# Kernel optimization log

Hardware: AMD Instinct MI355X
Metric: run time of the kernel (lower is better)

## Reference

```python
import math
import jax, jax.numpy as jnp
from jax import lax

D_MODEL = 1024
BATCH = 16
SEQ = 2048
DEPTH = 2
DEC_BATCH = 8
DEC_SEQ = 2048

HY_WIDTH = D_MODEL // 2
HY_ORDER = 2
FILT_EMB = 33
FILT_BANDS = (FILT_EMB - 1) // 2
FILT_HIDDEN = 64
DECAY_TARGET = 1e-2
FAST_DECAY_PCT = 0.3
SLOW_DECAY_PCT = 1.5
N_DIR = 2
HEAD_DIM = 64
N_Q_HEADS = (D_MODEL // 2) // HEAD_DIM
N_KV_HEADS = 2
GQA_GROUP = N_Q_HEADS // N_KV_HEADS
WINDOW = 128
BLOCK = 128
ROPE_THETA = 10000.0
ATTN_WIDTH = N_Q_HEADS * HEAD_DIM
KV_WIDTH = N_KV_HEADS * HEAD_DIM
HY_COLS = (HY_ORDER + 1) * HY_WIDTH
IN_COLS = HY_COLS + ATTN_WIDTH + 2 * KV_WIDTH + 2 * D_MODEL
SPLITS = (HY_COLS, HY_COLS + ATTN_WIDTH, HY_COLS + ATTN_WIDTH + KV_WIDTH,
          HY_COLS + ATTN_WIDTH + 2 * KV_WIDTH, HY_COLS + ATTN_WIDTH + 2 * KV_WIDTH + D_MODEL)
PEER_HEADS = 8
N_KEYS = 128
N_EXPERTS = N_KEYS * N_KEYS
PEER_TOPK = 16
PEER_QDIM = 256
PEER_HALF = PEER_QDIM // 2
PEER_CHUNK = 128
EPS = 1e-6


def rmsnorm(x, gain):
    x32 = x.astype(jnp.float32)
    y = x32 * lax.rsqrt(jnp.mean(x32 * x32, axis=-1, keepdims=True) + EPS)
    return y.astype(x.dtype) * gain


def rope(x):
    L = x.shape[1]
    inv = ROPE_THETA ** (-jnp.arange(0, HEAD_DIM, 2, dtype=jnp.float32) / HEAD_DIM)
    ang = jnp.arange(L, dtype=jnp.float32)[:, None] * inv[None, :]
    cos = jnp.cos(ang)[None, :, None, :]
    sin = jnp.sin(ang)[None, :, None, :]
    x32 = x.astype(jnp.float32)
    x1, x2 = x32[..., :HEAD_DIM // 2], x32[..., HEAD_DIM // 2:]
    return jnp.concatenate([x1 * cos - x2 * sin, x2 * cos + x1 * sin], axis=-1).astype(x.dtype)


def implicit_filters(L, w1, b1, freq, w2, b2, w3):
    f32 = jnp.float32
    t = jnp.linspace(0.0, 1.0, L, dtype=f32)[:, None]
    w = 2.0 * math.pi * jnp.arange(L, dtype=f32)[:, None] / L
    bands = jnp.linspace(1e-4, FILT_BANDS - 1, FILT_BANDS, dtype=f32)[None, :]
    z = jnp.concatenate([t, jnp.cos(bands * w), -jnp.sin(bands * w)], axis=-1)
    fr = freq.astype(f32)
    a = jnp.sin(fr * (z @ w1.astype(f32) + b1.astype(f32)))
    a = jnp.sin(fr * (a @ w2.astype(f32) + b2.astype(f32)))
    hf = (a @ w3.astype(f32)).reshape(L, HY_ORDER, N_DIR, HY_WIDTH)
    max_decay = math.log(DECAY_TARGET) / FAST_DECAY_PCT
    min_decay = math.log(DECAY_TARGET) / SLOW_DECAY_PCT
    deltas = jnp.linspace(min_decay, max_decay, HY_WIDTH, dtype=f32)
    hf = hf * jnp.exp(-t * jnp.abs(deltas))[:, None, None, :]
    h_full = jnp.concatenate([hf[:, :, 0], jnp.zeros((1, HY_ORDER, HY_WIDTH), f32), hf[:0:-1, :, 1]], axis=0)
    return jnp.fft.rfft(h_full, axis=0)


def fftconv(u, Hf, bias):
    L = u.shape[1]
    u32 = u.astype(jnp.float32)
    U = jnp.fft.rfft(u32, n=2 * L, axis=1)
    y = jnp.fft.irfft(U * Hf[None], n=2 * L, axis=1)[:, :L]
    return (y + u32 * bias.astype(jnp.float32)).astype(u.dtype)


def window_attention(q, k, v, sink):
    B, L = q.shape[0], q.shape[1]
    nb = L // BLOCK
    qb = q.reshape(B, nb, BLOCK, N_KV_HEADS, GQA_GROUP, HEAD_DIM)
    pad = ((0, 0), (BLOCK, BLOCK), (0, 0), (0, 0))
    kp = jnp.pad(k, pad).reshape(B, nb + 2, BLOCK, N_KV_HEADS, HEAD_DIM)
    vp = jnp.pad(v, pad).reshape(B, nb + 2, BLOCK, N_KV_HEADS, HEAD_DIM)
    kb = jnp.concatenate([kp[:, :-2], kp[:, 1:-1], kp[:, 2:]], axis=2)
    vb = jnp.concatenate([vp[:, :-2], vp[:, 1:-1], vp[:, 2:]], axis=2)
    s = jnp.einsum('bnqkgd,bnjkd->bnkgqj', qb, kb).astype(jnp.float32) * (HEAD_DIM ** -0.5)
    blk = jnp.arange(nb)[:, None, None] * BLOCK
    qpos = blk + jnp.arange(BLOCK)[None, :, None]
    kpos = blk - BLOCK + jnp.arange(3 * BLOCK)[None, None, :]
    valid = (jnp.abs(kpos - qpos) <= WINDOW) & (kpos >= 0) & (kpos < L)
    s = jnp.where(valid[None, :, None, None], s, -jnp.inf)
    sk = sink.astype(jnp.float32).reshape(N_KV_HEADS, GQA_GROUP)[None, None, :, :, None, None]
    m = jnp.maximum(jnp.max(s, axis=-1, keepdims=True), sk)
    p = jnp.exp(s - m)
    p = p / (jnp.sum(p, axis=-1, keepdims=True) + jnp.exp(sk - m))
    o = jnp.einsum('bnkgqj,bnjkd->bnqkgd', p.astype(v.dtype), vb)
    return o.reshape(B, L, ATTN_WIDTH)


def token_mixer(h, w_in, conv_w, conv_b, f_w1, f_b1, f_freq, f_w2, f_b2, f_w3, f_bias,
                q_gain, k_gain, sink, w_pa, w_pb, w_out):
    B, L, _ = h.shape
    z = h @ w_in
    hy, q, k, v, ga, gb = jnp.split(z, SPLITS, axis=-1)
    hp = jnp.pad(hy, ((0, 0), (1, 1), (0, 0)))
    hy = hp[:, :-2] * conv_w[0] + hp[:, 1:-1] * conv_w[1] + hp[:, 2:] * conv_w[2] + conv_b
    v0, x1, x2 = jnp.split(hy, HY_ORDER + 1, axis=-1)
    Hf = implicit_filters(L, f_w1, f_b1, f_freq, f_w2, f_b2, f_w3)
    zz = x1 * fftconv(v0, Hf[:, 0], f_bias[0])
    ya = x2 * fftconv(zz, Hf[:, 1], f_bias[1])
    q = rope(rmsnorm(q.reshape(B, L, N_Q_HEADS, HEAD_DIM), q_gain))
    k = rope(rmsnorm(k.reshape(B, L, N_KV_HEADS, HEAD_DIM), k_gain))
    v = v.reshape(B, L, N_KV_HEADS, HEAD_DIM)
    yb = window_attention(q, k, v, sink)
    merged = jax.nn.sigmoid(ga) * (ya @ w_pa) + jax.nn.sigmoid(gb) * (yb @ w_pb)
    return merged @ w_out


def peer(h, wq, k1, k2, u_tab, v_tab):
    B, L, D = h.shape
    T = B * L
    ht = h.reshape(T, D)
    q = (ht @ wq).reshape(T, PEER_HEADS, PEER_QDIM)
    s1 = jnp.einsum('thd,nd->thn', q[..., :PEER_HALF], k1).astype(jnp.float32)
    s2 = jnp.einsum('thd,nd->thn', q[..., PEER_HALF:], k2).astype(jnp.float32)
    v1, i1 = lax.top_k(s1, PEER_TOPK)
    v2, i2 = lax.top_k(s2, PEER_TOPK)
    cand = (v1[..., :, None] + v2[..., None, :]).reshape(T, PEER_HEADS, PEER_TOPK * PEER_TOPK)
    vs, ic = lax.top_k(cand, PEER_TOPK)
    e1 = jnp.take_along_axis(i1, ic // PEER_TOPK, axis=-1)
    e2 = jnp.take_along_axis(i2, ic % PEER_TOPK, axis=-1)
    idx = e1 * N_KEYS + e2
    g = jax.nn.softmax(vs, axis=-1).astype(h.dtype)
    nc = T // PEER_CHUNK

    def chunk(args):
        xc, ec, gc = args
        a = jnp.einsum('td,thkd->thk', xc, u_tab[ec])
        w = gc * jax.nn.gelu(a, approximate=False)
        return jnp.einsum('thk,thkd->td', w, v_tab[ec])

    y = lax.map(chunk, (ht.reshape(nc, PEER_CHUNK, D),
                        idx.reshape(nc, PEER_CHUNK, PEER_HEADS, PEER_TOPK),
                        g.reshape(nc, PEER_CHUNK, PEER_HEADS, PEER_TOPK)))
    return y.reshape(B, L, D)


def trunk(x, c, w_mod, b_mod, g_norm1, g_norm2, w_in, conv_w, conv_b, f_w1, f_b1, f_freq, f_w2, f_b2, f_w3,
          f_bias, q_gain, k_gain, sink, w_pa, w_pb, w_out, peer_wq, peer_k1, peer_k2, peer_u, peer_v):
    for l in range(DEPTH):
        mod = jax.nn.silu(c) @ w_mod[l] + b_mod[l]
        sh1, sc1, gt1, sh2, sc2, gt2 = [m[:, None, :] for m in jnp.split(mod, 6, axis=-1)]
        h = rmsnorm(x, g_norm1[l]) * (1.0 + sc1) + sh1
        x = x + gt1 * token_mixer(h, w_in[l], conv_w[l], conv_b[l], f_w1[l], f_b1[l], f_freq[l], f_w2[l],
                                  f_b2[l], f_w3[l], f_bias[l], q_gain[l], k_gain[l], sink[l],
                                  w_pa[l], w_pb[l], w_out[l])
        h = rmsnorm(x, g_norm2[l]) * (1.0 + sc2) + sh2
        x = x + gt2 * peer(h, peer_wq[l], peer_k1[l], peer_k2[l], peer_u[l], peer_v[l])
    return x


def setup_inputs(seed: int = 0) -> dict:
    key = jax.random.key(seed)
    ks = iter(jax.random.split(key, 32))
    f32 = jnp.float32

    def nrm(shape, scale):
        return jax.random.normal(next(ks), shape, f32) * scale

    def gain(shape):
        return 1.0 + nrm(shape, 0.02)

    D = D_MODEL
    return {
        'x_prompt': nrm((BATCH, SEQ, D), 1.0),
        'x_sample': nrm((DEC_BATCH, DEC_SEQ, D), 1.0),
        'c_prompt': nrm((BATCH, D), 1.0),
        'c_sample': nrm((DEC_BATCH, D), 1.0),
        'w_mod': nrm((DEPTH, D, 6 * D), 0.5 * D ** -0.5),
        'b_mod': nrm((DEPTH, 6 * D), 0.02),
        'g_norm1': gain((DEPTH, D)),
        'g_norm2': gain((DEPTH, D)),
        'w_in': nrm((DEPTH, D, IN_COLS), D ** -0.5),
        'conv_w': nrm((DEPTH, 3, HY_COLS), 3 ** -0.5),
        'conv_b': nrm((DEPTH, HY_COLS), 0.02),
        'f_w1': nrm((DEPTH, FILT_EMB, FILT_HIDDEN), FILT_EMB ** -0.5),
        'f_b1': nrm((DEPTH, FILT_HIDDEN), 0.02),
        'f_freq': gain((DEPTH, FILT_HIDDEN)),
        'f_w2': nrm((DEPTH, FILT_HIDDEN, FILT_HIDDEN), FILT_HIDDEN ** -0.5),
        'f_b2': nrm((DEPTH, FILT_HIDDEN), 0.02),
        'f_w3': nrm((DEPTH, FILT_HIDDEN, HY_ORDER * N_DIR * HY_WIDTH), 0.02),
        'f_bias': nrm((DEPTH, HY_ORDER, HY_WIDTH), 0.5),
        'q_gain': gain((DEPTH, HEAD_DIM)),
        'k_gain': gain((DEPTH, HEAD_DIM)),
        'sink': nrm((DEPTH, N_Q_HEADS), 0.5),
        'w_pa': nrm((DEPTH, HY_WIDTH, D), HY_WIDTH ** -0.5),
        'w_pb': nrm((DEPTH, ATTN_WIDTH, D), ATTN_WIDTH ** -0.5),
        'w_out': nrm((DEPTH, D, D), D ** -0.5),
        'peer_wq': nrm((DEPTH, D, PEER_HEADS * PEER_QDIM), D ** -0.5),
        'peer_k1': nrm((DEPTH, N_KEYS, PEER_HALF), PEER_HALF ** -0.5),
        'peer_k2': nrm((DEPTH, N_KEYS, PEER_HALF), PEER_HALF ** -0.5),
        'peer_u': nrm((DEPTH, N_EXPERTS, D), D ** -0.5),
        'peer_v': nrm((DEPTH, N_EXPERTS, D), PEER_HEADS ** -0.5),
    }


def reference(x_prompt, x_sample, c_prompt, c_sample, w_mod, b_mod, g_norm1, g_norm2, w_in, conv_w, conv_b,
              f_w1, f_b1, f_freq, f_w2, f_b2, f_w3, f_bias, q_gain, k_gain, sink, w_pa, w_pb, w_out,
              peer_wq, peer_k1, peer_k2, peer_u, peer_v):
    y_prompt = trunk(x_prompt, c_prompt, w_mod, b_mod, g_norm1, g_norm2, w_in, conv_w, conv_b, f_w1, f_b1,
                     f_freq, f_w2, f_b2, f_w3, f_bias, q_gain, k_gain, sink, w_pa, w_pb, w_out,
                     peer_wq, peer_k1, peer_k2, peer_u, peer_v)
    y_sample = trunk(x_sample, c_sample, w_mod, b_mod, g_norm1, g_norm2, w_in, conv_w, conv_b, f_w1, f_b1,
                     f_freq, f_w2, f_b2, f_w3, f_bias, q_gain, k_gain, sink, w_pa, w_pb, w_out,
                     peer_wq, peer_k1, peer_k2, peer_u, peer_v)
    return (y_prompt, y_sample)
```

## Files before the change

### kernel.hip

```cpp
#include <hip/hip_runtime.h>
#include <hip/hip_bf16.h>
#include <hip/hip_cooperative_groups.h>
#include <cstdio>
#include <cstdint>
namespace cg = cooperative_groups;

typedef unsigned short bf16_t;
using bf16x8 = __attribute__((ext_vector_type(8))) short;
using f32x16 = __attribute__((ext_vector_type(16))) float;

constexpr int DM = 1024;
constexpr int NB = 24;
constexpr int SEQ = 2048;
constexpr int NTOK = NB * SEQ;
constexpr int NBP = 16;
constexpr int INC = 4352;
constexpr int HYC = 1536;
constexpr int HYW = 512;
constexpr int QKVC = 768;
constexpr int TM = 192;
constexpr int NTILE = NTOK / TM;
constexpr int NTHR = 512;
constexpr int NEXP = 16384;
constexpr int SMEM_BYTES = 155648;
// ... 350 lines not shown
    p.mod[((size_t)l * NB + b) * 6144 + cc * 64 + c2] = sum;
  }
}

__device__ void p0_filter_item(const Params& p, int l, int tc, char* smem) {
  float* feat = (float*)smem;
  float* a1 = feat + 32 * 33;
  float* a2 = a1 + 32 * 64;
  bf16_t* stage = (bf16_t*)(a2 + 32 * 64);
  const int tid = otid();
  const int t0 = tc * 32;
  __syncthreads();
  for (int e = tid; e < 32 * 33; e += NTHR) {
    int pp = e / 33, f = e % 33;
    int ti = t0 + pp;
    float v;
    if (f == 0) v = (float)ti / (float)(SEQ - 1);
    else {
      int bi = (f - 1) & 15;
      float band = 1e-4f + (float)bi * ((15.f - 1e-4f) / 15.f);
      float wv = 2.0f * 3.14159265358979323846f * (float)ti / (float)SEQ;
      float arg = band * wv;
      v = (f <= 16) ? cosf(arg) : -sinf(arg);
    }
    feat[pp * 33 + f] = v;
  }
  __syncthreads();
  const float* w1 = p.f_w1 + l * 33 * 64; const float* b1 = p.f_b1 + l * 64; const float* fq = p.f_freq + l * 64;
  const float* w2 = p.f_w2 + l * 64 * 64; const float* b2 = p.f_b2 + l * 64;
  for (int e = tid; e < 32 * 64; e += NTHR) {
    int pp = e >> 6, j = e & 63;
    float s = b1[j];
    for (int f = 0; f < 33; ++f) s += feat[pp * 33 + f] * w1[f * 64 + j];
    a1[pp * 64 + j] = sinf(fq[j] * s);
  }
  __syncthreads();
  for (int e = tid; e < 32 * 64; e += NTHR) {
    int pp = e >> 6, j = e & 63;
    float s = b2[j];
    for (int i = 0; i < 64; ++i) s += a1[pp * 64 + i] * w2[i * 64 + j];
    a2[pp * 64 + j] = sinf(fq[j] * s);
  }
  __syncthreads();
  const float* w3 = p.f_w3 + (size_t)l * 64 * 2048;
  const float min_decay = logf(1e-2f) / 1.5f, max_decay = logf(1e-2f) / 0.3f;
  for (int q = 0; q < 4; ++q) {
    const int n = tid + 512 * q;
    const int c = n & 511;
    float wr[64];
#pragma unroll
    for (int i = 0; i < 64; ++i) wr[i] = w3[i * 2048 + n];
    const float delta = fabsf(min_decay + (max_decay - min_decay) * (float)c / 511.f);
    for (int pp = 0; pp < 32; ++pp) {
      float s = 0.f;
#pragma unroll
      for (int i = 0; i < 64; ++i) s += a2[pp * 64 + i] * wr[i];
      float tt = (float)(t0 + pp) / (float)(SEQ - 1);
      s *= __expf(-tt * delta);
      if (t0 + pp == 0 && ((n >> 9) & 1) == 0) s += p.f_bias[(l * 2 + (n >> 10)) * 512 + c];
      stage[n * 32 + pp] = f2bf(s);
    }
  }
  __syncthreads();
  for (int e = tid; e < 2048 * 32; e += NTHR) {
    int n = e >> 5, pp = e & 31;
    int o = n >> 10, d = (n >> 9) & 1, c = n & 511;
    int t = t0 + pp;
    bf16_t* g = p.Gf + ((size_t)((l * 2 + o) * 512 + c)) * 4096;
    if (d == 0) g[2048 - t] = stage[n * 32 + pp];
    else if (t >= 1) g[2048 + t] = stage[n * 32 + pp];
    if (t == 0 && d == 0) g[0] = 0;
  }
}

__device__ void p0_rope_item(const Params& p, int it) {
  int e = it * 512 + otid();
  int pos = e >> 5, i = e & 31;
  float inv = powf(10000.f, -(float)(2 * i) / 64.f);
  float ang = (float)pos * inv;
  p.rope[e * 2 + 0] = cosf(ang);
  p.rope[e * 2 + 1] = sinf(ang);
}

constexpr int P0_TR_PER_LAYER = 16 * 68 + 8 * 16 + 8 * 16 + 16 * 16;
constexpr int P0_N_TR = 2 * P0_TR_PER_LAYER;
constexpr int P0_N_WC = 2 * 16 * 16;
constexpr int P0_N_MOD = 2 * 96;
constexpr int P0_N_FILT = 2 * 64;
constexpr int P0_N_ROPE = 128;
constexpr int P0_TOTAL = P0_N_MOD + P0_N_FILT + P0_N_WC + P0_N_ROPE + P0_N_TR;

__device__ void phase_p0(const Params& p, char* smem) {
  if (blockIdx.x == 0 && threadIdx.x < 32) p.wq[threadIdx.x] = 0u;
  if (blockIdx.x == 0 && threadIdx.x == 64) p.wq[64] = 0u;
  for (int it = blockIdx.x; it < P0_TOTAL; it += gridDim.x) {
    int i = it;
    if (i < P0_N_MOD) { p0_mod_item(p, i / 96, i % 96, smem); continue; }
    i -= P0_N_MOD;
    if (i < P0_N_FILT) { p0_filter_item(p, i / 64, i % 64, smem); continue; }
    i -= P0_N_FILT;
    if (i < P0_N_WC) { p0_wc_item(p, i >> 8, (i >> 4) & 15, i & 15, smem); continue; }
    i -= P0_N_WC;
    if (i < P0_N_ROPE) { p0_rope_item(p, i); continue; }
    i -= P0_N_ROPE;
    {
      int l = i / P0_TR_PER_LAYER, j = i % P0_TR_PER_LAYER;
      if (j < 16 * 68) { p0_transpose_tile(p.w_in + (size_t)l * DM * INC, p.WinT + (size_t)l * INC * DM, DM, INC, j / 68, j % 68, smem); continue; }
      j -= 16 * 68;
      if (j < 128) { p0_transpose_tile(p.w_pa + (size_t)l * HYW * DM, p.WpaT + (size_t)l * DM * HYW, HYW, DM, j / 16, j % 16, smem); continue; }
      j -= 128;
      if (j < 128) { p0_transpose_tile(p.w_pb + (size_t)l * HYW * DM, p.WpbT + (size_t)l * DM * HYW, HYW, DM, j / 16, j % 16, smem); continue; }
      j -= 128;
      p0_transpose_tile(p.w_out + (size_t)l * DM * DM, p.WoutT + (size_t)l * DM * DM, DM, DM, j / 16, j % 16, smem);
    }
  }
}

__device__ void norm_rows(const Params& p, int tile, int l, int which, bool from_inputs, char* smem) {
  float* scl = (float*)smem;
  float* shf = scl + 2048;
  const int tid = otid(), lane = tid & 63, w = tid >> 6;
  const int tok0 = tile * TM;
  const int b0 = tok0 >> 11;
  const float* g = (which ? p.g2 : p.g1) + l * DM;
  __syncthreads();
  for (int e = tid; e < 2048; e += NTHR) {
    int bi = e >> 10, j = e & 1023;
    int b = b0 + bi; if (b > NB - 1) b = NB - 1;
    const float* m = p.mod + ((size_t)l * NB + b) * 6144 + which * 3072;
    scl[e] = g[j] * (1.f + m[1024 + j]);
    shf[e] = m[j];
  }
  __syncthreads();
  for (int r = w; r < TM; r += 8) {
    const int tok = tok0 + r;
    const int bi = (tok >> 11) - b0;
    const float* xr = from_inputs ? xrow_in(p, tok) : (p.out + (size_t)tok * DM);
    float4 v[4];
    float ss = 0.f;
#pragma unroll
    for (int i = 0; i < 4; ++i) {
      v[i] = *(const float4*)(xr + lane * 4 + 256 * i);
      ss += v[i].x * v[i].x + v[i].y * v[i].y + v[i].z * v[i].z + v[i].w * v[i].w;
    }
    ss = wave_sum(ss);
    const float rs = rsqrtf(ss * (1.f / DM) + 1e-6f);
#pragma unroll
    for (int i = 0; i < 4; ++i) {
      const int j = lane * 4 + 256 * i;
      const float4 sc4 = *(const float4*)(scl + bi * 1024 + j);
      const float4 sh4 = *(const float4*)(shf + bi * 1024 + j);
      uint2 o;
      o.x = pack2(v[i].x * rs * sc4.x + sh4.x, v[i].y * rs * sc4.y + sh4.y);
      o.y = pack2(v[i].z * rs * sc4.z + sh4.z, v[i].w * rs * sc4.w + sh4.w);
      *(uint2*)(p.hbuf + (size_t)tok * DM + j) = o;
    }
  }
  __syncthreads();
}

__device__ void phase_c(const Params& p, int tile, int l, bool from_inputs, char* smem) {
  norm_rows(p, tile, l, 0, from_inputs, smem);
  const int tid = otid();
  const int tok0 = tile * TM;
  const bf16_t* A = p.hbuf + (size_t)tok0 * DM;
  const bf16_t* W = p.WinT + (size_t)l * INC * DM;
  float* ct = (float*)smem;
  f32x16 acc[3][2];
#pragma unroll 1
  for (int nt = 0; nt < 9; ++nt) {
    gemm_core2<2>(A, DM, W + (size_t)nt * 256 * DM, DM, DM, smem, acc);
#pragma unroll 1
    for (int half = 0; half < 2; ++half) {
      const int nc = nt * 2 + half;
      if (nc < 12) {
        acc_to_lds_T<2>(acc, ct, half);
        lds_barrier();
#pragma unroll 1
        for (int it = tid; it < 128 * 24; it += NTHR) {
          const int tg = it % 24, nl = it / 24;
          const float4 a = *(const float4*)(ct + nl * LDT + tg * 8), b4 = *(const float4*)(ct + nl * LDT + tg * 8 + 4);
          uint4 o; o.x = pack2(a.x, a.y); o.y = pack2(a.z, a.w); o.z = pack2(b4.x, b4.y); o.w = pack2(b4.z, b4.w);
          const int tok = tok0 + tg * 8;
          const int b = tok >> 11, sq = tok & 2047;
          *(uint4*)(p.zT + ((size_t)b * HYC + nc * 128 + nl) * SEQ + sq) = o;
        }
      } else {
        acc_to_lds<2>(acc, ct, 132, half);
        lds_barrier();
        store_tile_bf16(ct, p.zqkv, QKVC, tok0, nc * 128 - HYC);
      }
      lds_barrier();
    }
  }
}

__device__ __forceinline__ void load_conv8(const bf16_t* __restrict__ zrow, int s0, float w0, float w1, float w2, float cb, float (&o)[8]) {
  uint4 v = *(const uint4*)(zrow + s0);
  float z[10];
  z[0] = (s0 > 0) ? bf2f(zrow[s0 - 1]) : 0.f;
  z[1] = lo2f(v.x); z[2] = hi2f(v.x); z[3] = lo2f(v.y); z[4] = hi2f(v.y);
  z[5] = lo2f(v.z); z[6] = hi2f(v.z); z[7] = lo2f(v.w); z[8] = hi2f(v.w);
  z[9] = (s0 + 8 < SEQ) ? bf2f(zrow[s0 + 8]) : 0.f;
#pragma unroll
  for (int i = 0; i < 8; ++i) o[i] = z[i] * w0 + z[i + 1] * w1 + z[i + 2] * w2 + cb;
}

struct Conv8In { uint4 v; unsigned short l, r; };
__device__ __forceinline__ void conv8_load(const bf16_t* __restrict__ zrow, int s0, Conv8In& c) {
  c.v = *(const uint4*)(zrow + s0);
  c.l = (s0 > 0) ? zrow[s0 - 1] : (unsigned short)0;
  c.r = (s0 + 8 < SEQ) ? zrow[s0 + 8] : (unsigned short)0;
}
__device__ __forceinline__ void conv8_eval(const Conv8In& c, float w0, float w1, float w2, float cb, float (&o)[8]) {
  float z[10];
  z[0] = bf2f(c.l);
  z[1] = lo2f(c.v.x); z[2] = hi2f(c.v.x); z[3] = lo2f(c.v.y); z[4] = hi2f(c.v.y);
  z[5] = lo2f(c.v.z); z[6] = hi2f(c.v.z); z[7] = lo2f(c.v.w); z[8] = hi2f(c.v.w);
  z[9] = bf2f(c.r);
#pragma unroll
  for (int i = 0; i < 8; ++i) o[i] = z[i] * w0 + z[i + 1] * w1 + z[i + 2] * w2 + cb;
}

typedef short s16x4 __attribute__((ext_vector_type(4)));
__device__ __forceinline__ s16x4 tr_read4(const bf16_t* lds_ptr) {
  return __builtin_amdgcn_ds_read_tr16_b64_v4i16((__attribute__((address_space(3))) s16x4*)(lds_ptr));
}

constexpr int HY_GS_ELEMS = 4112;
constexpr int HY_US_ROWS = 2072;
__device__ __forceinline__ void hyena_load_g(const Params& p, int l, int o, int c, bf16_t* Gs, int tid) {
  const bf16_t* g = p.Gf + ((size_t)((l * 2 + o) * 512 + c)) * 4096;
  *(uint4*)(Gs + 8 + tid * 8) = *(const uint4*)(g + tid * 8);
  if (tid == 0) { unsigned z = 0; asm volatile("" : "+v"(z)); const uint4 z4 = make_uint4(z, z, z, z); *(uint4*)Gs = z4; *(uint4*)(Gs + 4104) = z4; }
}

__device__ __forceinline__ void hyena_kloop(const bf16_t* Gs, const bf16_t* us, int rho, int lane, f32x16 (&acc)[8]) {
#pragma unroll
// ... 243 lines not shown
      const float corr = __expf(mrun[nt] - mnew);
      mrun[nt] = mnew;
      float psum = 0.f;
#pragma unroll
      for (int r = 0; r < 16; ++r) { S[r] = __expf(S[r] - mnew); psum += S[r]; }
      lsum[nt] = lsum[nt] * corr + psum;
#pragma unroll
      for (int dm = 0; dm < 2; ++dm)
#pragma unroll
        for (int r = 0; r < 16; ++r) O[dm][nt][r] *= corr;
#pragma unroll
      for (int s2 = 0; s2 < 2; ++s2)
#pragma unroll
        for (int j = 0; j < 8; ++j) pf[nt][s2][j] = (short)f2bf(S[8 * s2 + j]);
    }
#pragma unroll
    for (int dm = 0; dm < 2; ++dm)
#pragma unroll
      for (int s2 = 0; s2 < 2; ++s2) {
        const bf16_t* vp = vbase + (32 * kt + 16 * s2) * VS + 32 * dm;
        const s16x4 v0 = tr_read4(vp);
        const s16x4 v1 = tr_read4(vp + 8 * VS);
        bf16x8 vf;
        vf[0] = v0[0]; vf[1] = v0[1]; vf[2] = v0[2]; vf[3] = v0[3];
        vf[4] = v1[0]; vf[5] = v1[1]; vf[6] = v1[2]; vf[7] = v1[3];
#pragma unroll
        for (int nt = 0; nt < 2; ++nt) O[dm][nt] = __builtin_amdgcn_mfma_f32_32x32x16_bf16(vf, pf[nt][s2], O[dm][nt], 0, 0, 0);
      }
  }
#pragma unroll
  for (int nt = 0; nt < 2; ++nt) {
    const float ltot = lsum[nt] + __shfl_xor(lsum[nt], 32, 64);
    const float inv = 1.f / ltot;
    const int qpos = Q0 + 32 * nt + n;
    bf16_t* yo = p.yb + ((size_t)(b * SEQ + qpos)) * 512 + head * 64;
#pragma unroll
    for (int dm = 0; dm < 2; ++dm)
#pragma unroll
      for (int g = 0; g < 4; ++g) {
        uint2 o;
        o.x = pack2(O[dm][nt][4 * g + 0] * inv, O[dm][nt][4 * g + 1] * inv);
        o.y = pack2(O[dm][nt][4 * g + 2] * inv, O[dm][nt][4 * g + 3] * inv);
        *(uint2*)(yo + 32 * dm + 8 * g + 4 * hh) = o;
      }
  }
}

typedef float f32x2 __attribute__((ext_vector_type(2)));
__device__ void table_item(const Params& p, int l, int it) {
  const int tid = otid();
  const int lane = tid & 63, w = tid >> 6;
  const int which = it >> 9, r0 = (it & 511) * 32 + w * 4;
  const float* src = (which ? p.peer_v : p.peer_u) + (size_t)l * NEXP * DM;
  unsigned char* dst = which ? p.tabV8 : p.tabU8;
  float* sc = which ? p.sclV : p.sclU;
  float4 v[4][4];
#pragma unroll
  for (int rr = 0; rr < 4; ++rr)
#pragma unroll
    for (int i = 0; i < 4; ++i) v[rr][i] = *(const float4*)(src + (size_t)(r0 + rr) * DM + lane * 4 + 256 * i);
#pragma unroll
  for (int rr = 0; rr < 4; ++rr) {
    const int e = r0 + rr;
    float mx = 0.f;
#pragma unroll
    for (int i = 0; i < 4; ++i)
      mx = fmaxf(mx, fmaxf(fmaxf(fabsf(v[rr][i].x), fabsf(v[rr][i].y)), fmaxf(fabsf(v[rr][i].z), fabsf(v[rr][i].w))));
#pragma unroll
    for (int m = 32; m >= 1; m >>= 1) mx = fmaxf(mx, __shfl_xor(mx, m, 64));
    const float scale = (mx > 0.f) ? 440.f / mx : 1.f;
#pragma unroll
    for (int i = 0; i < 4; ++i) {
      int pk = __builtin_amdgcn_cvt_pk_fp8_f32(v[rr][i].x * scale, v[rr][i].y * scale, 0, false);
      pk = __builtin_amdgcn_cvt_pk_fp8_f32(v[rr][i].z * scale, v[rr][i].w * scale, pk, true);
      const int x = 2 * i + (lane >> 5);
      *(int*)(dst + ((size_t)x * NEXP + e) * 128 + (lane & 31) * 4) = pk;
    }
    if (lane == 0) sc[e] = (mx > 0.f) ? mx * (1.f / 440.f) : 1.f;
  }
}

constexpr int DE_N_HY = 512, DE_N_AT = 768, DE_N_TB = 1024;
__device__ void phase_de(const Params& p, int l, char* smem) {
  for (int it = blockIdx.x; it < DE_N_HY + DE_N_AT + DE_N_TB; it += gridDim.x) {
    if (it < DE_N_HY) hyena_item(p, l, it, smem);
    else if (it < DE_N_HY + DE_N_AT) attn_item(p, l, it - DE_N_HY, smem);
    else table_item(p, l, it - DE_N_HY - DE_N_AT);
  }
}

__device__ void phase_f(const Params& p, int tile, int l, bool from_inputs, char* smem) {
  const int tid = otid();
  const int tok0 = tile * TM;
#pragma unroll 1
  for (int e = tid; e < TM * 64; e += NTHR) {
    const int r = e % TM, cg8 = e / TM;
    const int tok = tok0 + r, b = tok >> 11, sq = tok & 2047;
    const bf16_t* src = p.yaT + ((size_t)b * HYW + cg8 * 8) * SEQ + sq;
    uint4 o;
    o.x = (unsigned)src[0] | ((unsigned)src[SEQ] << 16);
    o.y = (unsigned)src[2 * SEQ] | ((unsigned)src[3 * SEQ] << 16);
    o.z = (unsigned)src[4 * SEQ] | ((unsigned)src[5 * SEQ] << 16);
    o.w = (unsigned)src[6 * SEQ] | ((unsigned)src[7 * SEQ] << 16);
    *(uint4*)(p.yatok + (size_t)tok * HYW + cg8 * 8) = o;
  }
  __syncthreads();
  const bf16_t* Ah = p.hbuf + (size_t)tok0 * DM;
  const bf16_t* Aya = p.yatok + (size_t)tok0 * HYW;
  const bf16_t* Ayb = p.yb + (size_t)tok0 * HYW;
  const bf16_t* Win = p.WinT + (size_t)l * INC * DM;
  const bf16_t* Wpa = p.WpaT + (size_t)l * DM * HYW;
  const bf16_t* Wpb = p.WpbT + (size_t)l * DM * HYW;
  float* ct = (float*)smem;
  f32x16 acc[3][2];
  unsigned sgp[3][2][8];
#pragma unroll 1
  for (int nc = 0; nc < 8; ++nc) {
    gemm_f1<1>(Ah, Ah, DM, Win + (size_t)(2304 + nc * 128) * DM, Win + (size_t)(3328 + nc * 128) * DM, DM, smem, acc);
#pragma unroll
    for (int mi = 0; mi < 3; ++mi)
#pragma unroll
      for (int ni = 0; ni < 2; ++ni)
#pragma unroll
        for (int q = 0; q < 8; ++q)
          sgp[mi][ni][q] = pack2(__builtin_amdgcn_rcpf(1.f + __expf(-acc[mi][ni][2 * q])), __builtin_amdgcn_rcpf(1.f + __expf(-acc[mi][ni][2 * q + 1])));
    gemm_f1<2>(Aya, Ayb, HYW, Wpa + (size_t)(nc * 128) * HYW, Wpb + (size_t)(nc * 128) * HYW, HYW, smem, acc);
    {
      const int tid_ = otid(); const int lane = tid_ & 63, w = tid_ >> 6, wm = w >> 2, wn = w & 3;
      const int n = wn * 32 + (lane & 31);
#pragma unroll
      for (int mi = 0; mi < 3; ++mi)
#pragma unroll
        for (int q = 0; q < 8; ++q) {
          const float m0 = lo2f(sgp[mi][0][q]) * acc[mi][0][2 * q] + lo2f(sgp[mi][1][q]) * acc[mi][1][2 * q];
          const float m1 = hi2f(sgp[mi][0][q]) * acc[mi][0][2 * q + 1] + hi2f(sgp[mi][1][q]) * acc[mi][1][2 * q + 1];
          ct[ACC_ROW(wm, mi, 2 * q, lane) * 132 + n] = m0;
          ct[ACC_ROW(wm, mi, 2 * q + 1, lane) * 132 + n] = m1;
        }
    }
    lds_barrier();
    store_tile_bf16(ct, p.merged, DM, tok0, nc * 128);
  }
  __syncthreads();
  const bf16_t* Am = p.merged + (size_t)tok0 * DM;
  const bf16_t* Wo = p.WoutT + (size_t)l * DM * DM;
  f32x16 acc2[3][2];
#pragma unroll 1
  for (int nt = 0; nt < 4; ++nt) {
    gemm_core2<2>(Am, DM, Wo + (size_t)(nt * 256) * DM, DM, DM, smem, acc2);
#pragma unroll 1
    for (int half = 0; half < 2; ++half) {
      acc_to_lds<2>(acc2, ct, 132, half);
      lds_barrier();
#pragma unroll 1
      for (int it = tid; it < 192 * 32; it += NTHR) {
        const int c4 = it & 31, r = it >> 5;
        const int tok = tok0 + r, b = tok >> 11;
        const int n = nt * 256 + half * 128 + c4 * 4;
        const float4 a = *(const float4*)(ct + r * 132 + c4 * 4);
        const float4 gt = *(const float4*)(p.mod + ((size_t)l * NB + b) * 6144 + 2048 + n);
        const float* xs = from_inputs ? xrow_in(p, tok) : (p.out + (size_t)tok * DM);
        float4 xo = *(const float4*)(xs + n);
        xo.x += gt.x * a.x; xo.y += gt.y * a.y; xo.z += gt.z * a.z; xo.w += gt.w * a.w;
        *(float4*)(p.out + (size_t)tok * DM + n) = xo;
      }
      lds_barrier();
    }
  }
  __syncthreads();
}

__device__ __forceinline__ void sort16_desc(float (&v)[16]) {
#pragma unroll
  for (int k = 2; k <= 16; k <<= 1)
#pragma unroll
    for (int j = k >> 1; j >= 1; j >>= 1)
#pragma unroll
      for (int i = 0; i < 16; ++i) {
        const int l = i ^ j;
        if (l > i) {
          const float hi = fmaxf(v[i], v[l]), lo = fminf(v[i], v[l]);
          if ((i & k) == 0) { v[i] = hi; v[l] = lo; } else { v[i] = lo; v[l] = hi; }
        }
      }
}
__device__ __forceinline__ void merge16_desc(float (&top)[16], const float (&g)[16]) {
#pragma unroll
  for (int i = 0; i < 16; ++i) top[i] = fmaxf(top[i], g[15 - i]);
#pragma unroll
  for (int j = 8; j >= 1; j >>= 1)
#pragma unroll
    for (int i = 0; i < 16; ++i) {
      const int l = i ^ j;
      if (l > i) { const float hi = fmaxf(top[i], top[l]), lo = fminf(top[i], top[l]); top[i] = hi; top[l] = lo; }
    }
}
__device__ __forceinline__ void topk_insert(float (&key)[16], float kx) {
#pragma unroll
  for (int i = 0; i < 16; ++i) {
    const float hi = fmaxf(key[i], kx);
    kx = fminf(key[i], kx);
    key[i] = hi;
  }
}

__device__ void phase_g(const Params& p, int tile, int l, char* smem) {
  norm_rows(p, tile, l, 1, false, smem);
  const int tid = otid();
  const int tok0 = tile * TM;
  const bf16_t* Ah = p.hbuf + (size_t)tok0 * DM;
  const bf16_t* Wc = p.WcT + (size_t)l * 2048 * DM;
  float* sc = (float*)smem;
  f32x16 acc[3][2];
  float v1k[16], v2k[16];
#pragma unroll
  for (int i = 0; i < 16; ++i) { v1k[i] = 0.f; v2k[i] = 0.f; }
#pragma unroll 1
  for (int ch = 0; ch < 16; ++ch) {
    if ((ch & 1) == 0) gemm_core2<2>(Ah, DM, Wc + (size_t)(ch * 128) * DM, DM, DM, smem, acc);
    acc_to_lds<2>(acc, sc, 129, ch & 1);
    __syncthreads();
    if (tid < TM) {
      float key[16];
      const float* row = sc + tid * 129;
#pragma unroll
      for (int i = 0; i < 16; ++i) key[i] = __uint_as_float((__float_as_uint(row[i]) & 0xFFFFFF80u) | (unsigned)i);
      sort16_desc(key);
#pragma unroll 1
      for (int j0 = 16; j0 < 128; j0 += 16) {
        float g[16];
#pragma unroll
        for (int i = 0; i < 16; ++i) g[i] = __uint_as_float((__float_as_uint(row[j0 + i]) & 0xFFFFFF80u) | (unsigned)(j0 + i));
        sort16_desc(g);
        merge16_desc(key, g);
      }
      if ((ch & 1) == 0) {
#pragma unroll
// ... 272 lines not shown
    __builtin_amdgcn_fence(__ATOMIC_ACQUIRE, "agent");
    asm volatile("s_waitcnt vmcnt(0)" ::: "memory");
  }
  __syncthreads();
}

__global__ void __launch_bounds__(NTHR) mega_kernel(Params p) {
  extern __shared__ __attribute__((aligned(16))) char smem[];
  cg::grid_group grid = cg::this_grid();
  unsigned epoch = 0;
  for (int rep = 0; rep < REP_P0; ++rep) phase_p0(p, smem);
  grid.sync();
  for (int l = 0; l < 2; ++l) {
    for (int rep = 0; rep < REP_C; ++rep)
    for (int tile = blockIdx.x; tile < NTILE; tile += gridDim.x) phase_c(p, tile, l, l == 0, smem);
    grid_bar(p.wq + 64, epoch);
    for (int rep = 0; rep < REP_DE; ++rep) phase_de(p, l, smem);
    grid_bar(p.wq + 64, epoch);
    for (int tile = blockIdx.x; tile < NTILE; tile += gridDim.x) {
      phase_f(p, tile, l, l == 0, smem);
      for (int rep = 0; rep < REP_G; ++rep) phase_g(p, tile, l, smem);
    }
    grid_bar(p.wq + 64, epoch);
    phase_i1(p, 2 * l, smem);
    grid_bar(p.wq + 64, epoch);
    phase_w(p);
    grid_bar(p.wq + 64, epoch);
    phase_i2(p, l, 2 * l + 1, smem);
    if (l == 0) grid_bar(p.wq + 64, epoch);
  }
}

extern "C" void kernel_launch(void* const* d_in, const int* in_sizes, int n_in, void* d_out, int out_size, void* d_ws,
                              size_t ws_size, hipStream_t stream) {
  Params p{};
  const float* const* in = (const float* const*)d_in;
  p.x_prompt = in[0]; p.x_sample = in[1]; p.c_prompt = in[2]; p.c_sample = in[3]; p.w_mod = in[4]; p.b_mod = in[5];
  p.g1 = in[6]; p.g2 = in[7]; p.w_in = in[8]; p.conv_w = in[9]; p.conv_b = in[10]; p.f_w1 = in[11]; p.f_b1 = in[12];
  p.f_freq = in[13]; p.f_w2 = in[14]; p.f_b2 = in[15]; p.f_w3 = in[16]; p.f_bias = in[17]; p.q_gain = in[18];
  p.k_gain = in[19]; p.sink = in[20]; p.w_pa = in[21]; p.w_pb = in[22]; p.w_out = in[23]; p.peer_wq = in[24];
  p.peer_k1 = in[25]; p.peer_k2 = in[26]; p.peer_u = in[27]; p.peer_v = in[28];
  p.out = (float*)d_out;
  char* ws = (char*)d_ws;
  size_t off = 0;
  auto carve = [&](size_t bytes) { char* r = ws + off; off += (bytes + 255) & ~(size_t)255; return r; };
  p.WinT = (bf16_t*)carve((size_t)2 * INC * DM * 2);
  p.WpaT = (bf16_t*)carve((size_t)2 * DM * HYW * 2);
  p.WpbT = (bf16_t*)carve((size_t)2 * DM * HYW * 2);
  p.WoutT = (bf16_t*)carve((size_t)2 * DM * DM * 2);
  p.WcT = (bf16_t*)carve((size_t)2 * 2048 * DM * 2);
  p.Gf = (bf16_t*)carve((size_t)2 * 2 * 512 * 4096 * 2);
  p.mod = (float*)carve((size_t)2 * NB * 6144 * 4);
  p.rope = (float*)carve((size_t)SEQ * 64 * 4);
  p.tabU8 = (unsigned char*)carve((size_t)NEXP * DM);
  p.tabV8 = (unsigned char*)carve((size_t)NEXP * DM);
  p.sclU = (float*)carve((size_t)NEXP * 4);
  p.sclV = (float*)carve((size_t)NEXP * 4);
  p.wq = (unsigned*)carve(1024);
  p.zT = (bf16_t*)carve((size_t)NB * HYC * SEQ * 2);
  p.yaT = (bf16_t*)carve((size_t)NTOK * HYW * 2);
  p.yb = (bf16_t*)carve((size_t)NTOK * HYW * 2);
  p.zqkv = (bf16_t*)carve((size_t)NTOK * QKVC * 2);
  p.hbuf = (bf16_t*)carve((size_t)NTOK * DM * 2);
  p.merged = p.zT;
  p.yatok = p.zT + (size_t)NTOK * DM;
  p.apart = (float*)p.zT;
  p.pidx = (unsigned short*)p.zqkv;
  p.pg = (float*)(p.zqkv + (size_t)NTOK * 128);
  p.pgu = p.pg + (size_t)NTOK * 128;
  p.wbuf = (bf16_t*)(p.pgu + (size_t)NTOK * 128);
  if (off > ws_size) fprintf(stderr, "workspace too small: need %zu have %zu\n", off, ws_size);

  static int grid_blocks = 0;
  if (!grid_blocks) {
    int dev = 0, cus = 0, per_cu = 0;
    hipGetDevice(&dev);
    hipDeviceGetAttribute(&cus, hipDeviceAttributeMultiprocessorCount, dev);
    hipFuncSetAttribute((const void*)mega_kernel, hipFuncAttributeMaxDynamicSharedMemorySize, SMEM_BYTES);
    hipOccupancyMaxActiveBlocksPerMultiprocessor(&per_cu, mega_kernel, NTHR, SMEM_BYTES);
    if (per_cu < 1) per_cu = 1;
    grid_blocks = cus * 1;
    if (grid_blocks > NTILE) grid_blocks = NTILE;
  }
  void* args[] = {&p};
  hipError_t e = hipLaunchCooperativeKernel((const void*)mega_kernel, dim3(grid_blocks), dim3(NTHR), args, SMEM_BYTES, stream);
  if (e != hipSuccess) fprintf(stderr, "cooperative launch failed: %s (grid %d)\n", hipGetErrorString(e), grid_blocks);
}
```

Measured before the change: 6.527 ms.

## Defer layer-1 weight prep into phase DE with atomic work queues and unroll loops

Splits the prologue so only layer-0 weight transposes and small precompute run up front. The layer-1 transposes and the wc items are appended to the layer-0 DE phase, and both phases now take work from a global atomic counter instead of a static stride, to balance uneven items. The counters are zeroed each call with a memset. norm_rows is restructured so each wave loads four rows at once for more memory-level parallelism, and two gather/epilogue loops are unrolled. The risks are contention on the atomics, an extra barrier per item, and a reliance on the wq slot layout and on the memset running before the launch.

```diff
diff --git a/kernel.hip b/kernel.hip
--- a/kernel.hip
+++ b/kernel.hip
@@ -456,38 +456,49 @@
   p.rope[e * 2 + 1] = sinf(ang);
 }
 
-constexpr int P0_TR_PER_LAYER = 16 * 68 + 8 * 16 + 8 * 16 + 16 * 16;
-constexpr int P0_N_TR = 2 * P0_TR_PER_LAYER;
-constexpr int P0_N_WC = 2 * 16 * 16;
+__device__ __forceinline__ int next_item(unsigned* cnt, char* smem) {
+  int* sh = (int*)(smem + SMEM_BYTES - 16);
+  __syncthreads();
+  if (threadIdx.x == 0) *sh = (int)atomicAdd(cnt, 1u);
+  __syncthreads();
+  return *sh;
+}
+
 constexpr int P0_N_MOD = 2 * 96;
 constexpr int P0_N_FILT = 2 * 64;
 constexpr int P0_N_ROPE = 128;
-constexpr int P0_TOTAL = P0_N_MOD + P0_N_FILT + P0_N_WC + P0_N_ROPE + P0_N_TR;
-
+constexpr int P0_N_WIN = 16 * 68;
+constexpr int P0A_TOTAL = P0_N_FILT + P0_N_MOD + P0_N_ROPE + P0_N_WIN;
+constexpr int P0_N_WC = 2 * 16 * 16;
+constexpr int P0_N_SMALL = 8 * 16 + 8 * 16 + 16 * 16;
+constexpr int P0B_TOTAL = P0_N_WC + P0_N_WIN + 2 * P0_N_SMALL;
+
+__device__ __forceinline__ void p0_win_tile(const Params& p, int l, int j, char* smem) {
+  p0_transpose_tile(p.w_in + (size_t)l * DM * INC, p.WinT + (size_t)l * INC * DM, DM, INC, j / 68, j % 68, smem);
+}
+__device__ void p0a_item(const Params& p, int i, char* smem) {
+  if (i < P0_N_FILT) { p0_filter_item(p, i / 64, i % 64, smem); return; }
+  i -= P0_N_FILT;
+  if (i < P0_N_MOD) { p0_mod_item(p, i / 96, i % 96, smem); return; }
+  i -= P0_N_MOD;
+  if (i < P0_N_ROPE) { p0_rope_item(p, i); return; }
+  i -= P0_N_ROPE;
+  p0_win_tile(p, 0, i, smem);
+}
+__device__ void p0b_item(const Params& p, int i, char* smem) {
+  if (i < P0_N_WC) { p0_wc_item(p, i >> 8, (i >> 4) & 15, i & 15, smem); return; }
+  i -= P0_N_WC;
+  if (i < P0_N_WIN) { p0_win_tile(p, 1, i, smem); return; }
+  i -= P0_N_WIN;
+  const int l = i / P0_N_SMALL; int j = i % P0_N_SMALL;
+  if (j < 128) { p0_transpose_tile(p.w_pa + (size_t)l * HYW * DM, p.WpaT + (size_t)l * DM * HYW, HYW, DM, j / 16, j % 16, smem); return; }
+  j -= 128;
+  if (j < 128) { p0_transpose_tile(p.w_pb + (size_t)l * HYW * DM, p.WpbT + (size_t)l * DM * HYW, HYW, DM, j / 16, j % 16, smem); return; }
+  j -= 128;
+  p0_transpose_tile(p.w_out + (size_t)l * DM * DM, p.WoutT + (size_t)l * DM * DM, DM, DM, j / 16, j % 16, smem);
+}
 __device__ void phase_p0(const Params& p, char* smem) {
-  if (blockIdx.x == 0 && threadIdx.x < 32) p.wq[threadIdx.x] = 0u;
-  if (blockIdx.x == 0 && threadIdx.x == 64) p.wq[64] = 0u;
-  for (int it = blockIdx.x; it < P0_TOTAL; it += gridDim.x) {
-    int i = it;
-    if (i < P0_N_MOD) { p0_mod_item(p, i / 96, i % 96, smem); continue; }
-    i -= P0_N_MOD;
-    if (i < P0_N_FILT) { p0_filter_item(p, i / 64, i % 64, smem); continue; }
-    i -= P0_N_FILT;
-    if (i < P0_N_WC) { p0_wc_item(p, i >> 8, (i >> 4) & 15, i & 15, smem); continue; }
-    i -= P0_N_WC;
-    if (i < P0_N_ROPE) { p0_rope_item(p, i); continue; }
-    i -= P0_N_ROPE;
-    {
-      int l = i / P0_TR_PER_LAYER, j = i % P0_TR_PER_LAYER;
-      if (j < 16 * 68) { p0_transpose_tile(p.w_in + (size_t)l * DM * INC, p.WinT + (size_t)l * INC * DM, DM, INC, j / 68, j % 68, smem); continue; }
-      j -= 16 * 68;
-      if (j < 128) { p0_transpose_tile(p.w_pa + (size_t)l * HYW * DM, p.WpaT + (size_t)l * DM * HYW, HYW, DM, j / 16, j % 16, smem); continue; }
-      j -= 128;
-      if (j < 128) { p0_transpose_tile(p.w_pb + (size_t)l * HYW * DM, p.WpbT + (size_t)l * DM * HYW, HYW, DM, j / 16, j % 16, smem); continue; }
-      j -= 128;
-      p0_transpose_tile(p.w_out + (size_t)l * DM * DM, p.WoutT + (size_t)l * DM * DM, DM, DM, j / 16, j % 16, smem);
-    }
-  }
+  for (int it = next_item(p.wq + 96, smem); it < P0A_TOTAL; it = next_item(p.wq + 96, smem)) p0a_item(p, it, smem);
 }
 
 __device__ void norm_rows(const Params& p, int tile, int l, int which, bool from_inputs, char* smem) {
@@ -506,28 +517,35 @@
     shf[e] = m[j];
   }
   __syncthreads();
-  for (int r = w; r < TM; r += 8) {
-    const int tok = tok0 + r;
-    const int bi = (tok >> 11) - b0;
-    const float* xr = from_inputs ? xrow_in(p, tok) : (p.out + (size_t)tok * DM);
-    float4 v[4];
-    float ss = 0.f;
-#pragma unroll
-    for (int i = 0; i < 4; ++i) {
-      v[i] = *(const float4*)(xr + lane * 4 + 256 * i);
-      ss += v[i].x * v[i].x + v[i].y * v[i].y + v[i].z * v[i].z + v[i].w * v[i].w;
-    }
-    ss = wave_sum(ss);
-    const float rs = rsqrtf(ss * (1.f / DM) + 1e-6f);
-#pragma unroll
-    for (int i = 0; i < 4; ++i) {
-      const int j = lane * 4 + 256 * i;
-      const float4 sc4 = *(const float4*)(scl + bi * 1024 + j);
-      const float4 sh4 = *(const float4*)(shf + bi * 1024 + j);
-      uint2 o;
-      o.x = pack2(v[i].x * rs * sc4.x + sh4.x, v[i].y * rs * sc4.y + sh4.y);
-      o.y = pack2(v[i].z * rs * sc4.z + sh4.z, v[i].w * rs * sc4.w + sh4.w);
-      *(uint2*)(p.hbuf + (size_t)tok * DM + j) = o;
+#pragma unroll 1
+  for (int r0 = w; r0 < TM; r0 += 32) {
+    float4 v[4][4];
+#pragma unroll
+    for (int q = 0; q < 4; ++q) {
+      const int tok = tok0 + r0 + 8 * q;
+      const float* xr = from_inputs ? xrow_in(p, tok) : (p.out + (size_t)tok * DM);
+#pragma unroll
+      for (int i = 0; i < 4; ++i) v[q][i] = *(const float4*)(xr + lane * 4 + 256 * i);
+    }
+#pragma unroll
+    for (int q = 0; q < 4; ++q) {
+      const int tok = tok0 + r0 + 8 * q;
+      const int bi = (tok >> 11) - b0;
+      float ss = 0.f;
+#pragma unroll
+      for (int i = 0; i < 4; ++i) ss += v[q][i].x * v[q][i].x + v[q][i].y * v[q][i].y + v[q][i].z * v[q][i].z + v[q][i].w * v[q][i].w;
+      ss = wave_sum(ss);
+      const float rs = rsqrtf(ss * (1.f / DM) + 1e-6f);
+#pragma unroll
+      for (int i = 0; i < 4; ++i) {
+        const int j = lane * 4 + 256 * i;
+        const float4 sc4 = *(const float4*)(scl + bi * 1024 + j);
+        const float4 sh4 = *(const float4*)(shf + bi * 1024 + j);
+        uint2 o;
+        o.x = pack2(v[q][i].x * rs * sc4.x + sh4.x, v[q][i].y * rs * sc4.y + sh4.y);
+        o.y = pack2(v[q][i].z * rs * sc4.z + sh4.z, v[q][i].w * rs * sc4.w + sh4.w);
+        *(uint2*)(p.hbuf + (size_t)tok * DM + j) = o;
+      }
     }
   }
   __syncthreads();
@@ -937,17 +955,19 @@
 
 constexpr int DE_N_HY = 512, DE_N_AT = 768, DE_N_TB = 1024;
 __device__ void phase_de(const Params& p, int l, char* smem) {
-  for (int it = blockIdx.x; it < DE_N_HY + DE_N_AT + DE_N_TB; it += gridDim.x) {
+  const int total = DE_N_HY + DE_N_AT + DE_N_TB + (l == 0 ? P0B_TOTAL : 0);
+  for (int it = next_item(p.wq + 100 + l, smem); it < total; it = next_item(p.wq + 100 + l, smem)) {
     if (it < DE_N_HY) hyena_item(p, l, it, smem);
     else if (it < DE_N_HY + DE_N_AT) attn_item(p, l, it - DE_N_HY, smem);
-    else table_item(p, l, it - DE_N_HY - DE_N_AT);
+    else if (it < DE_N_HY + DE_N_AT + DE_N_TB) table_item(p, l, it - DE_N_HY - DE_N_AT);
+    else p0b_item(p, it - DE_N_HY - DE_N_AT - DE_N_TB, smem);
   }
 }
 
 __device__ void phase_f(const Params& p, int tile, int l, bool from_inputs, char* smem) {
   const int tid = otid();
   const int tok0 = tile * TM;
-#pragma unroll 1
+#pragma unroll 4
   for (int e = tid; e < TM * 64; e += NTHR) {
     const int r = e % TM, cg8 = e / TM;
     const int tok = tok0 + r, b = tok >> 11, sq = tok & 2047;
@@ -1007,7 +1027,7 @@
     for (int half = 0; half < 2; ++half) {
       acc_to_lds<2>(acc2, ct, 132, half);
       lds_barrier();
-#pragma unroll 1
+#pragma unroll 4
       for (int it = tid; it < 192 * 32; it += NTHR) {
         const int c4 = it & 31, r = it >> 5;
         const int tok = tok0 + r, b = tok >> 11;
@@ -1446,6 +1466,7 @@
     grid_blocks = cus * 1;
     if (grid_blocks > NTILE) grid_blocks = NTILE;
   }
+  hipMemsetAsync(p.wq, 0, 1024, stream);
   void* args[] = {&p};
   hipError_t e = hipLaunchCooperativeKernel((const void*)mega_kernel, dim3(grid_blocks), dim3(NTHR), args, SMEM_BYTES, stream);
   if (e != hipSuccess) fprintf(stderr, "cooperative launch failed: %s (grid %d)\n", hipGetErrorString(e), grid_blocks);
```

Result: no change. 6.493 ms (-0.5%).
